# Kernel tuning notes

Measured on AMD Instinct MI355X. Metric: run time of the kernel, lower is better.

Reference implementation:

```python
"""Hybrid bidirectional encoder layer (Griffin-style parallel branches with learned gates).

Each layer (pre-RMSNorm, plain residual adds):
  x = x + 1/2 * SwiGLU_1(RMSNorm(x))                       # macaron half-step FFN
  h = RMSNorm(x); p = h @ W_in                               # ONE combined input projection
     columns of p: [c_q | c_kv | k_rope | x_rec | g_rec | gate_attn | gate_rec]
  y_attn = MLA(c_q, c_kv, k_rope) @ W_o_attn                # bidirectional multi-head latent attention
  y_rec  = (gelu(g_rec) * (LRU_fwd + LRU_bwd)(conv(x_rec))) @ W_o_rec   # bidirectional RG-LRU
  x = x + (sigmoid(gate_attn)*y_attn + sigmoid(gate_rec)*y_rec) @ W_out
  x = x + 1/2 * SwiGLU_2(RMSNorm(x))                       # macaron half-step FFN
Final RMSNorm.

Inputs: x_prompt (BATCH, SEQ, D_MODEL), x_sample (DEC_BATCH, DEC_SEQ, D_MODEL), weights with a
leading DEPTH axis. Outputs: (y_prompt (BATCH, SEQ, D_MODEL), y_sample (DEC_BATCH, DEC_SEQ, D_MODEL)).
"""
import jax, jax.numpy as jnp
from jax import lax
import numpy as np

D_MODEL = 2048
BATCH = 1
SEQ = 8192
DEPTH = 1
DEC_BATCH = 4
DEC_SEQ = 8192

N_HEADS = 16
QK_NOPE_DIM = 128
QK_ROPE_DIM = 64
V_HEAD_DIM = 128
Q_LORA_RANK = 512
KV_LORA_RANK = 512
ROPE_BASE = 10000.0
Q_BLOCK = 128
LRU_WIDTH = D_MODEL
LRU_BLOCKS = 16
LRU_BLOCK_W = LRU_WIDTH // LRU_BLOCKS
CONV_WIDTH = 4
CONV_LEFT = 2
LRU_C = 8.0
D_FF = ((8 * D_MODEL // 3 + 255) // 256) * 256
RMS_EPS = 1e-6
N_IN = Q_LORA_RANK + KV_LORA_RANK + QK_ROPE_DIM + 2 * LRU_WIDTH + 2 * D_MODEL
SPLIT_POINTS = tuple(int(v) for v in np.cumsum(
    [Q_LORA_RANK, KV_LORA_RANK, QK_ROPE_DIM, LRU_WIDTH, LRU_WIDTH]))


def rms_norm(x, g):
    xf = x.astype(jnp.float32)
    y = xf * lax.rsqrt(jnp.mean(xf * xf, axis=-1, keepdims=True) + RMS_EPS)
    return (y * g.astype(jnp.float32)).astype(x.dtype)


def swiglu_ffn(x, g, w_gate, w_up, w_down):
    h = rms_norm(x, g)
    return (jax.nn.silu(h @ w_gate) * (h @ w_up)) @ w_down


def rope_tables(seq_len, dtype):
    pos = jnp.arange(seq_len, dtype=jnp.float32)
    inv_freq = ROPE_BASE ** (-jnp.arange(0, QK_ROPE_DIM, 2, dtype=jnp.float32) / QK_ROPE_DIM)
    ang = pos[:, None] * inv_freq[None, :]
    return jnp.cos(ang).astype(dtype), jnp.sin(ang).astype(dtype)


def apply_rope(x, cos, sin):
    half = QK_ROPE_DIM // 2
    x1, x2 = x[..., :half], x[..., half:]
    return jnp.concatenate([x1 * cos - x2 * sin, x2 * cos + x1 * sin], axis=-1)


def mla_attention(q_nope, q_pe, k_nope, k_pe, v):
    B, S = q_nope.shape[0], q_nope.shape[1]
    nq = S // Q_BLOCK
    scale = (QK_NOPE_DIM + QK_ROPE_DIM) ** -0.5
    qn = q_nope.reshape(B, nq, Q_BLOCK, N_HEADS, QK_NOPE_DIM).transpose(1, 0, 2, 3, 4)
    qp = q_pe.reshape(B, nq, Q_BLOCK, N_HEADS, QK_ROPE_DIM).transpose(1, 0, 2, 3, 4)

    def block(args):
        qn_b, qp_b = args
        s = (jnp.einsum('bqhd,bkhd->bhqk', qn_b, k_nope)
             + jnp.einsum('bqhr,bkr->bhqk', qp_b, k_pe)).astype(jnp.float32) * scale
        p = jax.nn.softmax(s, axis=-1).astype(v.dtype)
        return jnp.einsum('bhqk,bkhd->bqhd', p, v)

    o = lax.map(block, (qn, qp))
    return o.transpose(1, 0, 2, 3, 4).reshape(B, S, N_HEADS * V_HEAD_DIM)


def centred_depthwise_conv(x, w, b):
    S = x.shape[1]
    xp = jnp.pad(x, ((0, 0), (CONV_LEFT, CONV_WIDTH - 1 - CONV_LEFT), (0, 0)))
    y = b
    for k in range(CONV_WIDTH):
        y = y + xp[:, k:k + S] * w[k]
    return y


def _lin_combine(e1, e2):
    a1, b1 = e1
    a2, b2 = e2
    return a1 * a2, a2 * b1 + b2


def rglru_direction(xc, w_a, b_a, w_i, b_i, lam, reverse):
    B, S, W = xc.shape
    xb = xc.reshape(B, S, LRU_BLOCKS, LRU_BLOCK_W)
    r = jax.nn.sigmoid((jnp.einsum('bsnk,nkj->bsnj', xb, w_a).reshape(B, S, W) + b_a).astype(jnp.float32))
    i = jax.nn.sigmoid((jnp.einsum('bsnk,nkj->bsnj', xb, w_i).reshape(B, S, W) + b_i).astype(jnp.float32))
    log_a = -LRU_C * r * jax.nn.softplus(-lam.astype(jnp.float32))
    a = jnp.exp(log_a)
    u = jnp.sqrt(-jnp.expm1(2.0 * log_a)) * (i * xc.astype(jnp.float32))
    _, h = lax.associative_scan(_lin_combine, (a, u), axis=1, reverse=reverse)
    return h


def gated_parallel_mixer(x, mix_norm, w_in, q_norm, w_uq, kv_norm, w_ukv, w_o_attn,
                         conv_w, conv_b, rg_w_a, rg_b_a, rg_w_i, rg_b_i, rg_lambda,
                         w_o_rec, w_out):
    B, S, _ = x.shape
    h = rms_norm(x, mix_norm)
    proj = h @ w_in
    c_q, c_kv, k_pe, x_rec, g_rec, gates = jnp.split(proj, SPLIT_POINTS, axis=-1)

    q = (rms_norm(c_q, q_norm) @ w_uq).reshape(B, S, N_HEADS, QK_NOPE_DIM + QK_ROPE_DIM)
    q_nope, q_pe = q[..., :QK_NOPE_DIM], q[..., QK_NOPE_DIM:]
    kv = (rms_norm(c_kv, kv_norm) @ w_ukv).reshape(B, S, N_HEADS, QK_NOPE_DIM + V_HEAD_DIM)
    k_nope, v = kv[..., :QK_NOPE_DIM], kv[..., QK_NOPE_DIM:]
    cos, sin = rope_tables(S, x.dtype)
    q_pe = apply_rope(q_pe, cos[:, None, :], sin[:, None, :])
    k_pe = apply_rope(k_pe, cos, sin)
    y_attn = mla_attention(q_nope, q_pe, k_nope, k_pe, v) @ w_o_attn

    xc = centred_depthwise_conv(x_rec, conv_w, conv_b)
    h_rec = (rglru_direction(xc, rg_w_a[0], rg_b_a[0], rg_w_i[0], rg_b_i[0], rg_lambda[0], False)
             + rglru_direction(xc, rg_w_a[1], rg_b_a[1], rg_w_i[1], rg_b_i[1], rg_lambda[1], True))
    y_rec = (jax.nn.gelu(g_rec) * h_rec.astype(x.dtype)) @ w_o_rec

    g_attn, g_r = jnp.split(jax.nn.sigmoid(gates), 2, axis=-1)
    return (g_attn * y_attn + g_r * y_rec) @ w_out


def encoder(x, ffn1_norm, ffn1_w_gate, ffn1_w_up, ffn1_w_down,
            mix_norm, w_in, q_norm, w_uq, kv_norm, w_ukv, w_o_attn,
            conv_w, conv_b, rg_w_a, rg_b_a, rg_w_i, rg_b_i, rg_lambda, w_o_rec, w_out,
            ffn2_norm, ffn2_w_gate, ffn2_w_up, ffn2_w_down, final_norm):
    for l in range(DEPTH):
        x = x + 0.5 * swiglu_ffn(x, ffn1_norm[l], ffn1_w_gate[l], ffn1_w_up[l], ffn1_w_down[l])
        x = x + gated_parallel_mixer(
            x, mix_norm[l], w_in[l], q_norm[l], w_uq[l], kv_norm[l], w_ukv[l], w_o_attn[l],
            conv_w[l], conv_b[l], rg_w_a[l], rg_b_a[l], rg_w_i[l], rg_b_i[l], rg_lambda[l],
            w_o_rec[l], w_out[l])
        x = x + 0.5 * swiglu_ffn(x, ffn2_norm[l], ffn2_w_gate[l], ffn2_w_up[l], ffn2_w_down[l])
    return rms_norm(x, final_norm)


def setup_inputs(seed: int = 0) -> dict:
    key = jax.random.key(seed)
    ks = jax.random.split(key, 32)
    f32 = jnp.float32

    def nrm(k, shape, fan_in):
        return jax.random.normal(k, shape, f32) * (fan_in ** -0.5)

    def gain(k, shape):
        return 1.0 + 0.02 * jax.random.normal(k, shape, f32)

    def bias(k, shape):
        return 0.02 * jax.random.normal(k, shape, f32)

    L = DEPTH
    u = jax.random.uniform(ks[20], (L, 2, LRU_WIDTH), f32, minval=0.9, maxval=0.999)
    s = u ** (1.0 / LRU_C)
    rg_lambda = jnp.log(s) - jnp.log1p(-s)
    return {
        "x_prompt": jax.random.normal(ks[0], (BATCH, SEQ, D_MODEL), f32),
        "x_sample": jax.random.normal(ks[1], (DEC_BATCH, DEC_SEQ, D_MODEL), f32),
        "ffn1_norm": gain(ks[2], (L, D_MODEL)),
        "ffn1_w_gate": nrm(ks[3], (L, D_MODEL, D_FF), D_MODEL),
        "ffn1_w_up": nrm(ks[4], (L, D_MODEL, D_FF), D_MODEL),
        "ffn1_w_down": nrm(ks[5], (L, D_FF, D_MODEL), D_FF),
        "mix_norm": gain(ks[6], (L, D_MODEL)),
        "w_in": nrm(ks[7], (L, D_MODEL, N_IN), D_MODEL),
        "q_norm": gain(ks[8], (L, Q_LORA_RANK)),
        "w_uq": nrm(ks[9], (L, Q_LORA_RANK, N_HEADS * (QK_NOPE_DIM + QK_ROPE_DIM)), Q_LORA_RANK),
        "kv_norm": gain(ks[10], (L, KV_LORA_RANK)),
        "w_ukv": nrm(ks[11], (L, KV_LORA_RANK, N_HEADS * (QK_NOPE_DIM + V_HEAD_DIM)), KV_LORA_RANK),
        "w_o_attn": nrm(ks[12], (L, N_HEADS * V_HEAD_DIM, D_MODEL), N_HEADS * V_HEAD_DIM),
        "conv_w": nrm(ks[13], (L, CONV_WIDTH, LRU_WIDTH), CONV_WIDTH),
        "conv_b": bias(ks[14], (L, LRU_WIDTH)),
        "rg_w_a": nrm(ks[15], (L, 2, LRU_BLOCKS, LRU_BLOCK_W, LRU_BLOCK_W), LRU_BLOCK_W),
        "rg_b_a": bias(ks[16], (L, 2, LRU_WIDTH)),
        "rg_w_i": nrm(ks[17], (L, 2, LRU_BLOCKS, LRU_BLOCK_W, LRU_BLOCK_W), LRU_BLOCK_W),
        "rg_b_i": bias(ks[18], (L, 2, LRU_WIDTH)),
        "rg_lambda": rg_lambda,
        "w_o_rec": nrm(ks[19], (L, LRU_WIDTH, D_MODEL), LRU_WIDTH),
        "w_out": nrm(ks[21], (L, D_MODEL, D_MODEL), D_MODEL),
        "ffn2_norm": gain(ks[22], (L, D_MODEL)),
        "ffn2_w_gate": nrm(ks[23], (L, D_MODEL, D_FF), D_MODEL),
        "ffn2_w_up": nrm(ks[24], (L, D_MODEL, D_FF), D_MODEL),
        "ffn2_w_down": nrm(ks[25], (L, D_FF, D_MODEL), D_FF),
        "final_norm": gain(ks[26], (D_MODEL,)),
    }


def reference(x_prompt, x_sample, ffn1_norm, ffn1_w_gate, ffn1_w_up, ffn1_w_down,
              mix_norm, w_in, q_norm, w_uq, kv_norm, w_ukv, w_o_attn,
              conv_w, conv_b, rg_w_a, rg_b_a, rg_w_i, rg_b_i, rg_lambda, w_o_rec, w_out,
              ffn2_norm, ffn2_w_gate, ffn2_w_up, ffn2_w_down, final_norm):
    y_prompt = encoder(x_prompt, ffn1_norm, ffn1_w_gate, ffn1_w_up, ffn1_w_down,
                       mix_norm, w_in, q_norm, w_uq, kv_norm, w_ukv, w_o_attn,
                       conv_w, conv_b, rg_w_a, rg_b_a, rg_w_i, rg_b_i, rg_lambda, w_o_rec, w_out,
                       ffn2_norm, ffn2_w_gate, ffn2_w_up, ffn2_w_down, final_norm)
    y_sample = encoder(x_sample, ffn1_norm, ffn1_w_gate, ffn1_w_up, ffn1_w_down,
                       mix_norm, w_in, q_norm, w_uq, kv_norm, w_ukv, w_o_attn,
                       conv_w, conv_b, rg_w_a, rg_b_a, rg_w_i, rg_b_i, rg_lambda, w_o_rec, w_out,
                       ffn2_norm, ffn2_w_gate, ffn2_w_up, ffn2_w_down, final_norm)
    return (y_prompt, y_sample)
```

## Files before the change

### kernel.hip

```cpp
#include <hip/hip_runtime.h>
#include <hip/hip_cooperative_groups.h>
#include <cstdio>
#include <cstdint>
namespace cg = cooperative_groups;

#ifndef MK_ONE_LAUNCH
#define MK_ONE_LAUNCH 1
#endif
#ifndef PH_MASK
#define PH_MASK 0xffffffffu
#endif
#define PHM(k) (((PH_MASK) >> (k)) & 1u)
#define LAUNDER_IDS int tidx_ = wv_ * 64 + (int)__builtin_amdgcn_mbcnt_hi(~0u, __builtin_amdgcn_mbcnt_lo(~0u, 0u)), bidx_ = blockIdx.x; asm volatile("" : "+v"(tidx_), "+s"(bidx_))

#define LAS __attribute__((address_space(3)))
typedef unsigned short bf16_t;
typedef short bf16x8 __attribute__((ext_vector_type(8)));
typedef short s16x4 __attribute__((ext_vector_type(4)));
typedef float f32x4 __attribute__((ext_vector_type(4)));
typedef float f32x2 __attribute__((ext_vector_type(2)));
typedef float f32x16 __attribute__((ext_vector_type(16)));
typedef unsigned u32x4 __attribute__((ext_vector_type(4)));
typedef unsigned u32x2 __attribute__((ext_vector_type(2)));

constexpr int DM = 2048, SEQ = 8192, NSEQ = 5, MTOT = NSEQ * SEQ, DFF = 5632;
constexpr int NIN = 9280, NINP = 9472;
constexpr int NQ = 3072, NKV = 4096;
constexpr int C_CQ = 0, C_CKV = 512, C_KPE = 1024, C_XREC = 1088, C_GREC = 3136, C_GA = 5184, C_GR = 7232;
constexpr float RMS_EPS = 1e-6f;
constexpr float QSCALE = 0.07216878364870322f * 1.4426950408889634f;

constexpr size_t MiB = 1u << 20;
constexpr size_t WS_COS = 0, WS_SIN = 1 * MiB, WS_C8 = 2 * MiB, WS_CTL = 3 * MiB, CTL_BYTES = 16384;
constexpr size_t WS_W1GU = 4 * MiB, WS_W1D = 48 * MiB, WS_W2GU = 70 * MiB, WS_W2D = 114 * MiB, WS_WIN = 136 * MiB, WS_WUQ = 173 * MiB,
                 WS_WUKV = 176 * MiB, WS_WOA = 180 * MiB, WS_WOR = 188 * MiB, WS_WOUT = 196 * MiB, WS_WG = 204 * MiB;
constexpr size_t WS_H = 206 * MiB, WS_ACT = 366 * MiB;
constexpr size_t WS_PROJ = 366 * MiB, WS_CQN = 514 * MiB, WS_CKVN = 522 * MiB, WS_KPE = 530 * MiB, WS_XC = 532 * MiB, WS_MERGED = 532 * MiB,
                 WS_Q = 564 * MiB, WS_KV = 612 * MiB, WS_T1 = 564 * MiB, WS_AF = 676 * MiB, WS_UF = 740 * MiB, WS_AB = 804 * MiB, WS_UB = 868 * MiB,
                 WS_ATTO = 932 * MiB, WS_YG = 964 * MiB, WS_AGGA = 996 * MiB, WS_AGGB = 1000 * MiB, WS_CARRY = 1004 * MiB, WS_END = 1008 * MiB;

constexpr int LDS_BYTES = 135168;
constexpr int NPH = 44;

__device__ __forceinline__ float bf2f(unsigned b) { return __uint_as_float(b << 16); }
__device__ __forceinline__ unsigned cvt_pk_bf16(float lo, float hi) { unsigned r; asm volatile("v_cvt_pk_bf16_f32 %0, %1, %2" : "=v"(r) : "v"(lo), "v"(hi)); return r; }
__device__ __forceinline__ float fsigmoid(float x) { return __builtin_amdgcn_rcpf(1.0f + __expf(-x)); }
// ... 5 lines not shown
    v += __int_as_float(__builtin_amdgcn_ds_swizzle(__float_as_int(v), 0x401f));
    auto rr = __builtin_amdgcn_permlane32_swap(__float_as_uint(v), __float_as_uint(v), false, false);
    return __uint_as_float(rr[0]) + __uint_as_float(rr[1]);
}
__device__ __forceinline__ float gelu_tanh(float x) {
    const float z = 0.7978845608028654f * (x + 0.044715f * x * x * x);
    const float e = __expf(2.0f * z);
    const float t = 1.0f - 2.0f * __builtin_amdgcn_rcpf(1.0f + e);
    return 0.5f * x * (1.0f + t);
}

namespace pg8 {
constexpr int BM = 256, BK = 64, HALF = 128, HTB = HALF * BK * 2, STAGE_BYTES = 8 * HTB, NXCD = 8, WGM = 4;
__host__ __device__ __forceinline__ int lds_byte(int r, int c) { const int st = (r >> 4) * 2 + (c >> 5), rr = r & 15, cc = c & 31, ob = rr * 64 + cc * 2; return st * 1024 + (ob ^ (((ob >> 9) & 1) << 5)); }
__host__ __device__ __forceinline__ void stage_rc(int b, int& R, int& C) { const int st = b / 1024, sb = b % 1024, swz = sb ^ (((sb >> 9) & 1) << 5); R = (st >> 1) * 16 + swz / 64; C = (st & 1) * 32 + (swz % 64) / 2; }
__host__ __device__ __forceinline__ int perm32(int rho) { const int n = rho >> 4, i = rho & 15; return 8 * (i >> 2) + 4 * n + (i & 3); }

struct Unit { int pm, pn; };
struct Gemm { const bf16_t* A; const bf16_t* Bt; };

struct StaticOrder {
    int nM, nN, nwg, G, c;
    __device__ void init(int M, int N, int G_, int c_) { nM = M / BM; nN = N / BM; nwg = nM * nN; G = G_; c = c_; }
    __device__ bool next(int i, Unit& u) const {
        const long L = (long)i * G + c; if (L >= nwg) return false;
        int wgid = (int)L; { const int q = nwg / NXCD, r = nwg % NXCD, xcd = wgid % NXCD, off = wgid / NXCD; wgid = (xcd < r ? xcd * (q + 1) : r * (q + 1) + (xcd - r) * q) + off; }
        const int nig = WGM * nN, gid = wgid / nig, fm = gid * WGM, gsz = (nM - fm) < WGM ? (nM - fm) : WGM;
        u.pm = fm + ((wgid % nig) % gsz); u.pn = (wgid % nig) / gsz; return true;
    }
};

template <class Epi, int GM, int GN, int GK, int LDA, int AMOD, int ASTRIDE>
__device__ __forceinline__ void gemm_phase(LAS unsigned char* lds, const Gemm g, const Epi& E, int wv_) {
    int tid_ = wv_ * 64 + (int)__builtin_amdgcn_mbcnt_hi(~0u, __builtin_amdgcn_mbcnt_lo(~0u, 0u)), bid_ = blockIdx.x; asm volatile("" : "+v"(tid_), "+s"(bid_));
    const int tid = tid_, wid = __builtin_amdgcn_readfirstlane(tid >> 6), lane = tid & 63, wr = wid >> 2, wc = wid & 3, fr = lane & 15, fq = lane >> 4;
    constexpr int K = GK, lda = LDA; int nt = K / BK; asm volatile("" : "+s"(nt));
    StaticOrder S; S.init(GM, GN, (int)gridDim.x, bid_);
    unsigned voffA[2], voffB[2];
#pragma unroll
    for (int i = 0; i < 2; ++i) { int R, C; stage_rc(tid * 16 + i * 8192, R, C); const int Rb = Epi::PERM ? ((R & ~31) + perm32(R & 31)) : R;
        voffA[i] = (unsigned)(R * lda + C) * 2u; voffB[i] = (unsigned)(Rb * K + C) * 2u; }
    const size_t kstep = (size_t)(BK * 2);
    const size_t hstepA = (size_t)HALF * lda * 2, tstepA = 2 * hstepA;
    const size_t hstepB = (size_t)HALF * K * 2, tstepB = 2 * hstepB;
    const unsigned ldsw = (unsigned)wid * 1024u;
    const int aoff = lds_byte(wr * 64 + fr, fq * 8), boff = lds_byte(wc * 32 + fr, fq * 8);
#define PG8_SA(b, h) (((b) * 2 + (h)) * HTB)
#define PG8_SB(b, h) ((4 + (b) * 2 + (h)) * HTB)
#define PG8_STAGE(bufoff, gbase, voff) do { _Pragma("unroll") for (int _i = 0; _i < 2; ++_i) \
        __builtin_amdgcn_global_load_lds((const unsigned*)((const char*)(gbase) + (voff)[_i]), (LAS unsigned*)(lds + (bufoff) + ldsw + _i * 8192), 16, 0, 0); } while (0)
#define PG8_LDA(dst, b, h) do { _Pragma("unroll") for (int m = 0; m < 4; ++m) _Pragma("unroll") for (int k = 0; k < 2; ++k) dst[m][k] = *(const LAS bf16x8*)(lds + PG8_SA(b, h) + aoff + m * 2048 + k * 1024); } while (0)
#define PG8_LDB(dst, b, h) do { _Pragma("unroll") for (int n = 0; n < 2; ++n) _Pragma("unroll") for (int k = 0; k < 2; ++k) dst[n][k] = *(const LAS bf16x8*)(lds + PG8_SB(b, h) + boff + n * 2048 + k * 1024); } while (0)
#define PG8_MMA(ai, bj, At, Bt) do { __builtin_amdgcn_s_setprio(1); _Pragma("unroll") for (int m = 0; m < 4; ++m) _Pragma("unroll") for (int n = 0; n < 2; ++n) _Pragma("unroll") for (int k = 0; k < 2; ++k) \
        acc[ai][bj][m][n] = __builtin_amdgcn_mfma_f32_16x16x32_bf16(Bt[n][k], At[m][k], acc[ai][bj][m][n], 0, 0, 0); __builtin_amdgcn_s_setprio(0); } while (0)
#define PG8_WAIT_V(n) asm volatile("s_waitcnt vmcnt(" #n ")" ::: "memory")
#define PG8_WAIT_L(n) asm volatile("s_waitcnt lgkmcnt(" #n ")" ::: "memory")
#define PG8_BAR __builtin_amdgcn_s_barrier()
#define PG8_SCHED __builtin_amdgcn_sched_barrier(0)
#define PG8_AOFF(pn) (AMOD ? (size_t)((pn) % (AMOD ? AMOD : 1)) * (size_t)ASTRIDE * 2 : (size_t)0)
    Unit cur, nxt; int ui = 0;
    if (!S.next(0, cur)) return;
    f32x4 acc[2][2][4][2];
#pragma unroll
    for (int a = 0; a < 2; ++a)
#pragma unroll
        for (int b = 0; b < 2; ++b)
#pragma unroll
// ... 184 lines not shown
struct EpiMerge {
    static constexpr bool PERM = true;
    const bf16_t* gate; int ldg; const bf16_t* T1; bf16_t* O;
    __device__ __forceinline__ void operator()(const Acc& acc, const Unit& u, int wr, int wc, int fr, int fq) const {
        const int row0 = u.pm * BM + wr * 64 + fr;
#pragma unroll
        for (int ai = 0; ai < 2; ++ai)
#pragma unroll
            for (int m = 0; m < 4; ++m) { const int row = row0 + ai * HALF + m * 16;
#pragma unroll
                for (int bj = 0; bj < 2; ++bj) { const int col0 = u.pn * BM + bj * HALF + wc * 32 + 8 * fq;
                    const u32x4 gw = *(const u32x4*)(gate + (size_t)row * ldg + col0); const u32x4 tw = *(const u32x4*)(T1 + (size_t)row * DM + col0);
                    f32x4 v0 = acc[ai][bj][m][0], v1 = acc[ai][bj][m][1];
                    const f32x4 t0 = {bf2f(tw.x & 0xffffu), bf2f(tw.x >> 16), bf2f(tw.y & 0xffffu), bf2f(tw.y >> 16)}, t1 = {bf2f(tw.z & 0xffffu), bf2f(tw.z >> 16), bf2f(tw.w & 0xffffu), bf2f(tw.w >> 16)};
                    v0[0] = t0[0] + v0[0] * fsigmoid(bf2f(gw.x & 0xffffu)); v0[1] = t0[1] + v0[1] * fsigmoid(bf2f(gw.x >> 16)); v0[2] = t0[2] + v0[2] * fsigmoid(bf2f(gw.y & 0xffffu)); v0[3] = t0[3] + v0[3] * fsigmoid(bf2f(gw.y >> 16));
                    v1[0] = t1[0] + v1[0] * fsigmoid(bf2f(gw.z & 0xffffu)); v1[1] = t1[1] + v1[1] * fsigmoid(bf2f(gw.z >> 16)); v1[2] = t1[2] + v1[2] * fsigmoid(bf2f(gw.w & 0xffffu)); v1[3] = t1[3] + v1[3] * fsigmoid(bf2f(gw.w >> 16));
                    u32x4 w; w.x = cvt_pk_bf16(v0[0], v0[1]); w.y = cvt_pk_bf16(v0[2], v0[3]); w.z = cvt_pk_bf16(v1[0], v1[1]); w.w = cvt_pk_bf16(v1[2], v1[3]);
                    *(u32x4*)(O + (size_t)row * DM + col0) = w; } asm volatile("" ::: "memory"); }
    }
};
}

namespace att {
constexpr int NW = 8, QBLK = 32, KVBLK = 64;
constexpr int LDQ = NQ, LDKV = NKV, LDO = DM;
constexpr int SLOT_K = 24576, SLOT_V = 16384, KR_OFF = 16384;
constexpr int OFF_K = 0, OFF_V = 3 * SLOT_K, OFF_WS = OFF_V + 3 * SLOT_V;
constexpr float THRL = 11.0f;
#define KNSWZ(row, colB) ((row) * 256 + ((colB) ^ (((row) & 15) << 4)))
#define KRSWZ(row, colB) ((row) * 128 + ((colB) ^ ((((row) >> 1) & 7) << 4)))
#define SBAR() __builtin_amdgcn_sched_barrier(0)
__device__ __forceinline__ int crow(int r, int hi) { return (r & 3) + 8 * (r >> 2) + 4 * hi; }

__device__ __forceinline__ void partialSM(f32x16& p0, f32x16& p1, float& m_reg, float& mn, float& alpha) {
    float pmax = p0[0];
#pragma unroll
    for (int r = 1; r < 16; ++r) pmax = fmaxf(pmax, p0[r]);
#pragma unroll
    for (int r = 0; r < 16; ++r) pmax = fmaxf(pmax, p1[r]);
    { auto rr = __builtin_amdgcn_permlane32_swap(__float_as_uint(pmax), __float_as_uint(pmax), false, false);
      pmax = fmaxf(__uint_as_float(rr[0]), __uint_as_float(rr[1])); }
    if (__builtin_expect(__all(pmax - m_reg <= THRL), 1)) { mn = m_reg; alpha = 1.f; }
    else { mn = fmaxf(m_reg, pmax); alpha = __builtin_amdgcn_exp2f(m_reg - mn); m_reg = mn; }
#pragma unroll
    for (int r = 0; r < 16; ++r) p0[r] = p0[r] - mn;
#pragma unroll
    for (int r = 0; r < 16; ++r) p1[r] = p1[r] - mn;
#pragma unroll
    for (int r = 0; r < 16; ++r) p0[r] = __builtin_amdgcn_exp2f(p0[r]);
}
__device__ __forceinline__ void finishSM(f32x16& p0, f32x16& p1, float alpha, float& l_reg, bf16x8& pa0, bf16x8& pa1, bf16x8& pa2, bf16x8& pa3) {
#pragma unroll
    for (int r = 0; r < 16; ++r) p1[r] = __builtin_amdgcn_exp2f(p1[r]);
    float ps = 0;
#pragma unroll
    for (int r = 0; r < 16; ++r) ps += p0[r];
#pragma unroll
    for (int r = 0; r < 16; ++r) ps += p1[r];
    { auto rr = __builtin_amdgcn_permlane32_swap(__float_as_uint(ps), __float_as_uint(ps), false, false);
      ps = __uint_as_float(rr[0]) + __uint_as_float(rr[1]); }
    l_reg = l_reg * alpha + ps;
#define PK4(P, BASE, OUT) do { unsigned a0 = cvt_pk_bf16(P[BASE + 0], P[BASE + 1]), a1 = cvt_pk_bf16(P[BASE + 2], P[BASE + 3]);   \
    unsigned b0 = cvt_pk_bf16(P[BASE + 4], P[BASE + 5]), b1 = cvt_pk_bf16(P[BASE + 6], P[BASE + 7]);                              \
    auto r0 = __builtin_amdgcn_permlane32_swap(a0, b0, false, false); auto r1 = __builtin_amdgcn_permlane32_swap(a1, b1, false, false); \
    u32x4 w = {r0[0], r1[0], r0[1], r1[1]}; OUT = *reinterpret_cast<bf16x8*>(&w); } while (0)
    PK4(p0, 0, pa0); PK4(p0, 8, pa1); PK4(p1, 0, pa2); PK4(p1, 8, pa3);
#undef PK4
}
__device__ __forceinline__ void qkt(f32x16& p0, f32x16& p1, const char* Kn, const bf16x8* qr, int r32, int hi) {
    const char* Kr = Kn + KR_OFF;
    p0 = f32x16{}; p1 = f32x16{};
    __builtin_amdgcn_s_setprio(1);
#pragma unroll
    for (int d0 = 0; d0 < 8; ++d0) { const int cb = (d0 * 16 + hi * 8) * 2;
        const bf16x8 b0 = *reinterpret_cast<const bf16x8*>(Kn + KNSWZ(r32, cb));
        const bf16x8 b1 = *reinterpret_cast<const bf16x8*>(Kn + KNSWZ(32 + r32, cb));
        p0 = __builtin_amdgcn_mfma_f32_32x32x16_bf16(b0, qr[d0], p0, 0, 0, 0);
        p1 = __builtin_amdgcn_mfma_f32_32x32x16_bf16(b1, qr[d0], p1, 0, 0, 0); }
#pragma unroll
    for (int d0 = 0; d0 < 4; ++d0) { const int cb = (d0 * 16 + hi * 8) * 2;
        const bf16x8 b0 = *reinterpret_cast<const bf16x8*>(Kr + KRSWZ(r32, cb));
        const bf16x8 b1 = *reinterpret_cast<const bf16x8*>(Kr + KRSWZ(32 + r32, cb));
        p0 = __builtin_amdgcn_mfma_f32_32x32x16_bf16(b0, qr[8 + d0], p0, 0, 0, 0);
        p1 = __builtin_amdgcn_mfma_f32_32x32x16_bf16(b1, qr[8 + d0], p1, 0, 0, 0); }
}
__device__ __forceinline__ int v_st(int k, int c) { const int kk = (k & ~0xC) | ((k & 4) << 1) | ((k & 8) >> 1); return ((kk >> 3) * 4 + (c >> 5)) * 512 + ((kk & 7) * 32 + (c & 31)) * 2; }
__device__ __forceinline__ int v_rd_base(int lane) { return ((lane & 3) << 3) | (((lane >> 2) & 3) << 6) | (((lane >> 4) & 1) << 5) | (((lane >> 5) & 1) << 8); }
constexpr int v_rd_off(int d0, int ks, int half) { return d0 * 512 + ks * 4096 + half * 2048; }
template <int OFF> __device__ __forceinline__ s16x4 tr_read(int vb) {
    s16x4 r; asm volatile("ds_read_b64_tr_b16 %0, %1 offset:%2" : "=&v"(r) : "v"(vb), "i"(OFF) : "memory"); return r;
}
template <int D0> __device__ __forceinline__ void pv_one(f32x16& od, int vb, bf16x8 pa0, bf16x8 pa1, bf16x8 pa2, bf16x8 pa3) {
    const s16x4 l0 = tr_read<v_rd_off(D0, 0, 0)>(vb), h0 = tr_read<v_rd_off(D0, 0, 1)>(vb), l1 = tr_read<v_rd_off(D0, 1, 0)>(vb), h1 = tr_read<v_rd_off(D0, 1, 1)>(vb);
    const s16x4 l2 = tr_read<v_rd_off(D0, 2, 0)>(vb), h2 = tr_read<v_rd_off(D0, 2, 1)>(vb), l3 = tr_read<v_rd_off(D0, 3, 0)>(vb), h3 = tr_read<v_rd_off(D0, 3, 1)>(vb);
    asm volatile("s_waitcnt lgkmcnt(0)" ::: "memory"); SBAR();
#define PK(L, H) (bf16x8){L[0], L[1], L[2], L[3], H[0], H[1], H[2], H[3]}
    od = __builtin_amdgcn_mfma_f32_32x32x16_bf16(pa0, PK(l0, h0), od, 0, 0, 0);
    od = __builtin_amdgcn_mfma_f32_32x32x16_bf16(pa1, PK(l1, h1), od, 0, 0, 0);
    od = __builtin_amdgcn_mfma_f32_32x32x16_bf16(pa2, PK(l2, h2), od, 0, 0, 0);
    od = __builtin_amdgcn_mfma_f32_32x32x16_bf16(pa3, PK(l3, h3), od, 0, 0, 0);
#undef PK
}
__device__ __forceinline__ void pv_d0(f32x16* o, int vb, bf16x8 pa0, bf16x8 pa1, bf16x8 pa2, bf16x8 pa3) {
    pv_one<0>(o[0], vb, pa0, pa1, pa2, pa3); pv_one<1>(o[1], vb, pa0, pa1, pa2, pa3); pv_one<2>(o[2], vb, pa0, pa1, pa2, pa3); pv_one<3>(o[3], vb, pa0, pa1, pa2, pa3);
}

__device__ __forceinline__ void attn_unit(const bf16_t* __restrict__ Qb, const bf16_t* __restrict__ Kn, const bf16_t* __restrict__ Vh, const bf16_t* __restrict__ Kr,
                                          bf16_t* __restrict__ Ob, int seq, char* lds, int wv_) { LAUNDER_IDS;
    const int tid = tidx_, wid = __builtin_amdgcn_readfirstlane(tid >> 6), lane = tid & 63, r32 = lane & 31, hi = lane >> 5;
    LAS unsigned char* lds3 = (LAS unsigned char*)lds;
    float* ws = (float*)(lds + OFF_WS) + wid * 64; float* li_l = ws; float* al_l = ws + 32;
    float m_reg = -1e30f, l_reg = 0; f32x16 o[4] = {}; bf16x8 qr[12];
    const bf16_t* Qw = Qb + (long)(wid * QBLK + r32) * LDQ + hi * 8;
#pragma unroll
    for (int d0 = 0; d0 < 12; ++d0) qr[d0] = *reinterpret_cast<const bf16x8*>(Qw + d0 * 16);
    unsigned gkn[2], gv[2], gkr;
#pragma unroll
    for (int i = 0; i < 2; ++i) { const int c = wid * 2 + i; const int row = c * 4 + (lane >> 4), slot = lane & 15; gkn[i] = (unsigned)(row * (LDKV * 2) + ((slot ^ (row & 15)) << 4));
        const int st = c * 2 + (lane >> 5), kk = (st >> 2) * 8 + ((lane & 31) >> 2), k = (kk & ~0xC) | ((kk & 4) << 1) | ((kk & 8) >> 1), col = (st & 3) * 32 + (lane & 3) * 8; gv[i] = (unsigned)(k * (LDKV * 2) + col * 2); }
    { const int row = wid * 8 + (lane >> 3), slot = lane & 7; gkr = (unsigned)(row * 128 + ((slot ^ ((row >> 1) & 7)) << 4)); }
    const int vb0 = (int)(uintptr_t)(lds + OFF_V) + v_rd_base(lane);
#define DMA(t, slot) do { const char* kt_ = (const char*)Kn + (size_t)(t) * (KVBLK * LDKV * 2); const char* vt_ = (const char*)Vh + (size_t)(t) * (KVBLK * LDKV * 2); const char* rt_ = (const char*)Kr + (size_t)(t) * (KVBLK * 128); \
    _Pragma("unroll") for (int i_ = 0; i_ < 2; ++i_) { \
      __builtin_amdgcn_global_load_lds((const unsigned*)(kt_ + gkn[i_]), (LAS unsigned*)(lds3 + OFF_K + (slot) * SLOT_K + (wid * 2 + i_) * 1024), 16, 0, 0); \
      __builtin_amdgcn_global_load_lds((const unsigned*)(vt_ + gv[i_]), (LAS unsigned*)(lds3 + OFF_V + (slot) * SLOT_V + (wid * 2 + i_) * 1024), 16, 0, 0); } \
    __builtin_amdgcn_global_load_lds((const unsigned*)(rt_ + gkr), (LAS unsigned*)(lds3 + OFF_K + (slot) * SLOT_K + KR_OFF + wid * 1024), 16, 0, 0); } while (0)
#define WAIT_BAR() asm volatile("s_waitcnt vmcnt(0) lgkmcnt(0)\n\ts_barrier" ::: "memory")
#define RESC(a) do { if (__any((a) < 1.f)) { if (hi == 0) al_l[r32] = (a); asm volatile("s_waitcnt lgkmcnt(0)" ::: "memory"); \
    _Pragma("unroll") for (int d = 0; d < 4; ++d) _Pragma("unroll") for (int r = 0; r < 16; ++r) o[d][r] *= al_l[crow(r, hi)]; } } while (0)
    f32x16 pA0, pA1, pB0, pB1; float mnA, mnB, alA, alB; bf16x8 pa0, pa1, pa2, pa3; const int NT = seq / KVBLK;
    DMA(0, 0); DMA(1, 1); WAIT_BAR();
    qkt(pA0, pA1, lds + OFF_K, qr, r32, hi); __builtin_amdgcn_s_setprio(0); partialSM(pA0, pA1, m_reg, mnA, alA);
    int s_prev = 0, s_cur = 1, s_next = 2;
#define ROT() do { const int t_ = s_prev; s_prev = s_cur; s_cur = s_next; s_next = t_; } while (0)
    for (int j = 1; j + 1 < NT; j += 2) {
        DMA(j + 1, s_next); SBAR();
        qkt(pB0, pB1, lds + OFF_K + s_cur * SLOT_K, qr, r32, hi);
        finishSM(pA0, pA1, alA, l_reg, pa0, pa1, pa2, pa3); __builtin_amdgcn_s_setprio(0); SBAR();
        pv_d0(o, vb0 + s_prev * SLOT_V, pa0, pa1, pa2, pa3); partialSM(pB0, pB1, m_reg, mnB, alB);
        RESC(alB); WAIT_BAR(); ROT();
        DMA(j + 2, s_next); SBAR();
        qkt(pA0, pA1, lds + OFF_K + s_cur * SLOT_K, qr, r32, hi);
        finishSM(pB0, pB1, alB, l_reg, pa0, pa1, pa2, pa3); __builtin_amdgcn_s_setprio(0); SBAR();
        pv_d0(o, vb0 + s_prev * SLOT_V, pa0, pa1, pa2, pa3); partialSM(pA0, pA1, m_reg, mnA, alA);
        RESC(alA); WAIT_BAR(); ROT();
    }
    SBAR(); qkt(pB0, pB1, lds + OFF_K + s_cur * SLOT_K, qr, r32, hi);
    finishSM(pA0, pA1, alA, l_reg, pa0, pa1, pa2, pa3); __builtin_amdgcn_s_setprio(0); SBAR();
    pv_d0(o, vb0 + s_prev * SLOT_V, pa0, pa1, pa2, pa3); partialSM(pB0, pB1, m_reg, mnB, alB);
    RESC(alB);
    finishSM(pB0, pB1, alB, l_reg, pa0, pa1, pa2, pa3); __builtin_amdgcn_s_setprio(0); SBAR();
    pv_d0(o, vb0 + s_cur * SLOT_V, pa0, pa1, pa2, pa3);
    if (hi == 0) li_l[r32] = l_reg; asm volatile("s_waitcnt lgkmcnt(0)" ::: "memory");
    float rli[16];
#pragma unroll
    for (int r = 0; r < 16; ++r) rli[r] = __builtin_amdgcn_rcpf(li_l[crow(r, hi)]);
    bf16_t* Ow = Ob + (long)(wid * QBLK) * LDO;
#pragma unroll
    for (int r = 0; r < 16; ++r) { const int orow = crow(r, hi);
#pragma unroll
        for (int d0 = 0; d0 < 4; ++d0) Ow[(long)orow * LDO + d0 * 32 + r32] = (bf16_t)(cvt_pk_bf16(o[d0][r] * rli[r], 0.f) & 0xffffu); }
    WAIT_BAR();
#undef DMA
#undef WAIT_BAR
#undef RESC
#undef ROT
}
}


#define XB_TMO      128
#define XB_XCNT(j)  (256  + 64 * (j))
#define XB_XSUB(j)  (1280 + 64 * (j))
#define XB_XGEN(j)  (2304 + 64 * (j))
#define XB_TOP      3328
#define XB_TOPGEN   3392
#define XCD_BAR_WORDS 3456
#define XB_SPIN_CAP (1u << 22)
__device__ __forceinline__ unsigned xb_ld(unsigned* p)              { return __hip_atomic_load(p, __ATOMIC_RELAXED, __HIP_MEMORY_SCOPE_AGENT); }
__device__ __forceinline__ unsigned xb_add(unsigned* p, unsigned v) { return __hip_atomic_fetch_add(p, v, __ATOMIC_RELAXED, __HIP_MEMORY_SCOPE_AGENT); }
__device__ __forceinline__ unsigned xb_xcc_id() { return (unsigned)__builtin_amdgcn_s_getreg((3 << 11) | 20) & 0xFu; }
#define XB_SPIN(cond, bar) do { unsigned _sp = 0; while (cond) { __builtin_amdgcn_s_sleep(1); \
// ... 92 lines not shown
#pragma unroll
    for (int j = 0; j < 8; ++j) { s0 += (v0[j].x * v0[j].x + v0[j].y * v0[j].y) + (v0[j].z * v0[j].z + v0[j].w * v0[j].w); s1 += (v1[j].x * v1[j].x + v1[j].y * v1[j].y) + (v1[j].z * v1[j].z + v1[j].w * v1[j].w); }
    const float r0 = rsqrtf(wave_sum(s0) * (1.f / DM) + RMS_EPS), r1 = rsqrtf(wave_sum(s1) * (1.f / DM) + RMS_EPS);
#pragma unroll
    for (int j = 0; j < 8; ++j) { const f32x4 gg = gr[64 * j]; xr0[64 * j] = v0[j] * r0 * gg; xr1[64 * j] = v1[j] * r1 * gg; }
}

__device__ __forceinline__ void phase_prologue(const Args& a, LAS unsigned char* lds, int wv_) { LAUNDER_IDS;
    const int tid = tidx_, lane = tid & 63, wave = tid >> 6;
    unsigned char* ws = a.ws;
    LAS float* scr = (LAS float*)(lds + wave * 16384);
    const int gw = bidx_ * 8 + wave, NGW = gridDim.x * 8;
    constexpr int I_GU = (DM / 64) * (DFF / 32), I_D = (DFF / 64) * (DM / 32), I_IN = (DM / 64) * (NIN / 32), I_UQ = (512 / 64) * (NQ / 32), I_UKV = (512 / 64) * (NKV / 32),
                  I_SQ = (DM / 64) * (DM / 32), I_G = 64 * 8;
    constexpr int NITEMS = 4 * I_GU + 2 * I_D + I_IN + I_UQ + I_UKV + 3 * I_SQ + I_G;
    for (int it = gw; it < NITEMS; it += NGW) {
        int r = it;
        if (r < I_GU) { transpose_item(a.in[3], DM, DFF, (bf16_t*)(ws + WS_W1GU), 1, 0, scr, r, lane); continue; } r -= I_GU;
        if (r < I_GU) { transpose_item(a.in[4], DM, DFF, (bf16_t*)(ws + WS_W1GU), 1, 128, scr, r, lane); continue; } r -= I_GU;
        if (r < I_GU) { transpose_item(a.in[23], DM, DFF, (bf16_t*)(ws + WS_W2GU), 1, 0, scr, r, lane); continue; } r -= I_GU;
        if (r < I_GU) { transpose_item(a.in[24], DM, DFF, (bf16_t*)(ws + WS_W2GU), 1, 128, scr, r, lane); continue; } r -= I_GU;
        if (r < I_D) { transpose_item(a.in[5], DFF, DM, (bf16_t*)(ws + WS_W1D), 0, 0, scr, r, lane); continue; } r -= I_D;
        if (r < I_D) { transpose_item(a.in[25], DFF, DM, (bf16_t*)(ws + WS_W2D), 0, 0, scr, r, lane); continue; } r -= I_D;
        if (r < I_IN) { transpose_item(a.in[7], DM, NIN, (bf16_t*)(ws + WS_WIN), 2, 0, scr, r, lane); continue; } r -= I_IN;
        if (r < I_UQ) { transpose_item(a.in[9], 512, NQ, (bf16_t*)(ws + WS_WUQ), 3, 0, scr, r, lane); continue; } r -= I_UQ;
        if (r < I_UKV) { transpose_item(a.in[11], 512, NKV, (bf16_t*)(ws + WS_WUKV), 0, 0, scr, r, lane); continue; } r -= I_UKV;
        if (r < I_SQ) { transpose_item(a.in[12], DM, DM, (bf16_t*)(ws + WS_WOA), 0, 0, scr, r, lane); continue; } r -= I_SQ;
        if (r < I_SQ) { transpose_item(a.in[20], DM, DM, (bf16_t*)(ws + WS_WOR), 0, 0, scr, r, lane); continue; } r -= I_SQ;
        if (r < I_SQ) { transpose_item(a.in[21], DM, DM, (bf16_t*)(ws + WS_WOUT), 0, 0, scr, r, lane); continue; } r -= I_SQ;
        { const int mat = r >> 3, sub = r & 7, type = mat & 1, db = mat >> 1;
          transpose_item((type ? a.in[17] : a.in[15]) + (size_t)db * 128 * 128, 128, 128, (bf16_t*)(ws + WS_WG), 0, mat * 128, scr, sub, lane); }
    }
    { const int gt = bidx_ * 512 + tid, NT = gridDim.x * 512; u32x4* p = (u32x4*)((bf16_t*)(ws + WS_WIN) + (size_t)NIN * DM);
      for (int i = gt; i < (NINP - NIN) * DM / 8; i += NT) p[i] = (u32x4){0u, 0u, 0u, 0u}; }
    { const int gt = bidx_ * 512 + tid, NT = gridDim.x * 512; float* cosT = (float*)(ws + WS_COS); float* sinT = (float*)(ws + WS_SIN); float* c8 = (float*)(ws + WS_C8);
      for (int i = gt; i < SEQ * 32; i += NT) { const int pos = i >> 5, j = i & 31; const float inv = powf(10000.0f, -(float)(2 * j) / 64.0f); const float ang = (float)pos * inv; cosT[i] = cosf(ang); sinT[i] = sinf(ang); }
      for (int i = gt; i < 2 * DM; i += NT) { const float l = a.in[19][i]; const float sp = (-l > 20.f) ? -l : log1pf(expf(-l)); c8[i] = 8.0f * sp; } }
    for (int m = 2 * gw; m < MTOT; m += 2 * NGW) { const float* xr = m < SEQ ? a.in[0] + (size_t)m * DM : a.in[1] + (size_t)(m - SEQ) * DM;
        rms_row2_bf16(xr, xr + DM, a.in[2], (bf16_t*)(ws + WS_H) + (size_t)m * DM, (bf16_t*)(ws + WS_H) + (size_t)(m + 1) * DM, lane); }
}

__device__ __forceinline__ void phase_norm(const Args& a, const float* g, int wv_) { LAUNDER_IDS;
    const int lane = tidx_ & 63, gw = bidx_ * 8 + (tidx_ >> 6), NGW = gridDim.x * 8;
    for (int m = 2 * gw; m < MTOT; m += 2 * NGW) rms_row2_bf16(a.out + (size_t)m * DM, a.out + (size_t)(m + 1) * DM, g, (bf16_t*)(a.ws + WS_H) + (size_t)m * DM, (bf16_t*)(a.ws + WS_H) + (size_t)(m + 1) * DM, lane);
}
__device__ __forceinline__ void phase_final_norm(const Args& a, int wv_) { LAUNDER_IDS;
    const int lane = tidx_ & 63, gw = bidx_ * 8 + (tidx_ >> 6), NGW = gridDim.x * 8;
    for (int m = 2 * gw; m < MTOT; m += 2 * NGW) rms_row2_f32_inplace(a.out + (size_t)m * DM, a.out + (size_t)(m + 1) * DM, a.in[26], lane);
}

__device__ __forceinline__ void phase_small(const Args& a, int wv_) { LAUNDER_IDS;
    unsigned char* ws = a.ws; const int tid = tidx_, lane = tid & 63, gw = bidx_ * 8 + (tid >> 6), NGW = gridDim.x * 8;
    const bf16_t* proj = (const bf16_t*)(ws + WS_PROJ);
    for (int row = gw; row < SEQ; row += NGW) {
        const u32x4 wq = *(const u32x4*)(proj + (size_t)row * NINP + C_CQ + lane * 8), wk = *(const u32x4*)(proj + (size_t)row * NINP + C_CKV + lane * 8);
        const unsigned pw = *(const unsigned*)(proj + (size_t)row * NINP + C_KPE + 2 * (lane & 31));
        const f32x4 gq0 = *(const f32x4*)(a.in[8] + lane * 8), gq1 = *(const f32x4*)(a.in[8] + lane * 8 + 4), gk0 = *(const f32x4*)(a.in[10] + lane * 8), gk1 = *(const f32x4*)(a.in[10] + lane * 8 + 4);
        const float c = ((const float*)(ws + WS_COS))[row * 32 + (lane & 31)], sn = ((const float*)(ws + WS_SIN))[row * 32 + (lane & 31)];
        float vq[8] = {bf2f(wq.x & 0xffffu), bf2f(wq.x >> 16), bf2f(wq.y & 0xffffu), bf2f(wq.y >> 16), bf2f(wq.z & 0xffffu), bf2f(wq.z >> 16), bf2f(wq.w & 0xffffu), bf2f(wq.w >> 16)};
        float vk[8] = {bf2f(wk.x & 0xffffu), bf2f(wk.x >> 16), bf2f(wk.y & 0xffffu), bf2f(wk.y >> 16), bf2f(wk.z & 0xffffu), bf2f(wk.z >> 16), bf2f(wk.w & 0xffffu), bf2f(wk.w >> 16)};
        float sq = 0.f, sk = 0.f;
#pragma unroll
        for (int j = 0; j < 8; ++j) { sq += vq[j] * vq[j]; sk += vk[j] * vk[j]; }
        const float rq = rsqrtf(wave_sum(sq) * (1.f / 512.f) + RMS_EPS), rk = rsqrtf(wave_sum(sk) * (1.f / 512.f) + RMS_EPS);
        u32x4 oq, ok;
        oq.x = cvt_pk_bf16(vq[0] * rq * gq0.x, vq[1] * rq * gq0.y); oq.y = cvt_pk_bf16(vq[2] * rq * gq0.z, vq[3] * rq * gq0.w); oq.z = cvt_pk_bf16(vq[4] * rq * gq1.x, vq[5] * rq * gq1.y); oq.w = cvt_pk_bf16(vq[6] * rq * gq1.z, vq[7] * rq * gq1.w);
        ok.x = cvt_pk_bf16(vk[0] * rk * gk0.x, vk[1] * rk * gk0.y); ok.y = cvt_pk_bf16(vk[2] * rk * gk0.z, vk[3] * rk * gk0.w); ok.z = cvt_pk_bf16(vk[4] * rk * gk1.x, vk[5] * rk * gk1.y); ok.w = cvt_pk_bf16(vk[6] * rk * gk1.z, vk[7] * rk * gk1.w);
        *(u32x4*)((bf16_t*)(ws + WS_CQN) + (size_t)row * 512 + lane * 8) = oq; *(u32x4*)((bf16_t*)(ws + WS_CKVN) + (size_t)row * 512 + lane * 8) = ok;
        if (lane < 32) { const float x1 = bf2f(pw & 0xffffu), x2 = bf2f(pw >> 16); *(unsigned*)((bf16_t*)(ws + WS_KPE) + (size_t)row * 64 + 2 * lane) = cvt_pk_bf16(x1 * c - x2 * sn, x2 * c + x1 * sn); }
    }
    const int gt = bidx_ * 512 + tid, NT = gridDim.x * 512; bf16_t* xc = (bf16_t*)(ws + WS_XC);
    for (int i = gt; i < (SEQ / 4) * (DM / 8); i += NT) {
        const int r0 = (i >> 8) * 4, c0 = (i & 255) * 8;
        u32x4 xr[7];
#pragma unroll
        for (int k = 0; k < 7; ++k) { const int t = r0 + k - 2; xr[k] = (t >= 0 && t < SEQ) ? *(const u32x4*)(proj + (size_t)t * NINP + C_XREC + c0) : (u32x4){0u, 0u, 0u, 0u}; }
        f32x4 wlo[4], whi[4];
#pragma unroll
        for (int k = 0; k < 4; ++k) { wlo[k] = *(const f32x4*)(a.in[13] + k * DM + c0); whi[k] = *(const f32x4*)(a.in[13] + k * DM + c0 + 4); }
        const f32x4 b0 = *(const f32x4*)(a.in[14] + c0), b1 = *(const f32x4*)(a.in[14] + c0 + 4);
#pragma unroll
        for (int r = 0; r < 4; ++r) { f32x4 lo = b0, hi = b1;
#pragma unroll
            for (int k = 0; k < 4; ++k) { const u32x4 w = xr[r + k];
                lo += (f32x4){bf2f(w.x & 0xffffu), bf2f(w.x >> 16), bf2f(w.y & 0xffffu), bf2f(w.y >> 16)} * wlo[k]; hi += (f32x4){bf2f(w.z & 0xffffu), bf2f(w.z >> 16), bf2f(w.w & 0xffffu), bf2f(w.w >> 16)} * whi[k]; }
            u32x4 o; o.x = cvt_pk_bf16(lo[0], lo[1]); o.y = cvt_pk_bf16(lo[2], lo[3]); o.z = cvt_pk_bf16(hi[0], hi[1]); o.w = cvt_pk_bf16(hi[2], hi[3]);
            *(u32x4*)(xc + (size_t)(r0 + r) * DM + c0) = o; }
    }
}

__device__ __forceinline__ void phase_scan1(const Args& a, int wv_) { LAUNDER_IDS;
    unsigned char* ws = a.ws; const int tid = tidx_;
    for (int it = bidx_; it < 1024; it += gridDim.x) {
        const int half = it & 1, dir = (it >> 1) & 1, c = it >> 2, ch = half * 1024 + tid * 2;
        const bf16_t* A = (const bf16_t*)(ws + (dir ? WS_AB : WS_AF)) + ch; const bf16_t* U = (const bf16_t*)(ws + (dir ? WS_UB : WS_UF)) + ch;
        f32x2 P = {1.f, 1.f}, Hh = {0.f, 0.f};
        unsigned awv[32], uwv[32];
#pragma unroll
        for (int i = 0; i < 32; ++i) { const int t = dir ? (c * 32 + 31 - i) : (c * 32 + i); awv[i] = *(const unsigned*)(A + (size_t)t * DM); uwv[i] = *(const unsigned*)(U + (size_t)t * DM); }
#pragma unroll
        for (int i = 0; i < 32; ++i) { const unsigned aw = awv[i], uw = uwv[i];
            const f32x2 av = {1.0f - bf2f(aw & 0xffffu), 1.0f - bf2f(aw >> 16)}, uv = {bf2f(uw & 0xffffu), bf2f(uw >> 16)}; Hh = av * Hh + uv; P = P * av; }
        *(f32x2*)((float*)(ws + WS_AGGA) + (size_t)(dir * 256 + c) * DM + ch) = P; *(f32x2*)((float*)(ws + WS_AGGB) + (size_t)(dir * 256 + c) * DM + ch) = Hh;
    }
}
__device__ __forceinline__ void phase_scan15(const Args& a, LAS unsigned char* lds, int wv_) { LAUNDER_IDS;
    if (bidx_ >= 32) return;
    unsigned char* ws = a.ws; const int tid = tidx_, seg = tid >> 6, cpl = tid & 63, idx = bidx_ * 64 + cpl, dir = idx >> 10, ch = (idx & 1023) * 2;
    const float* GA = (const float*)(ws + WS_AGGA) + (size_t)dir * 256 * DM + ch; const float* GB = (const float*)(ws + WS_AGGB) + (size_t)dir * 256 * DM + ch; float* CR = (float*)(ws + WS_CARRY) + (size_t)dir * 256 * DM + ch;
// ... 149 lines not shown
```

Baseline: 11.96 ms.

## Micro-tweak lane-id asm, first-tile softmax max, and faster rope/softplus tables

Replaces lane-id builtins with inline asm, and specialises the first attention tile's softmax so the running max starts at zero and the subtraction is skipped when the max is zero. The RoPE and softplus tables now use hardware exp2/sin/cos intrinsics and a series approximation in place of powf/cosf/log1pf. Zero constants are laundered through asm to change codegen. These target small scalar overheads in setup and in the attention inner loop, at the cost of some accuracy in the tables and extra branches in the softmax.

After: 11.94 ms. Within noise of the previous version (-0.2%).

```diff
diff --git a/kernel.hip b/kernel.hip
--- a/kernel.hip
+++ b/kernel.hip
@@ -11,7 +11,8 @@
 #define PH_MASK 0xffffffffu
 #endif
 #define PHM(k) (((PH_MASK) >> (k)) & 1u)
-#define LAUNDER_IDS int tidx_ = wv_ * 64 + (int)__builtin_amdgcn_mbcnt_hi(~0u, __builtin_amdgcn_mbcnt_lo(~0u, 0u)), bidx_ = blockIdx.x; asm volatile("" : "+v"(tidx_), "+s"(bidx_))
+#define LANE_ID_ASM(l) asm volatile("v_mbcnt_lo_u32_b32 %0, -1, 0\n\tv_mbcnt_hi_u32_b32 %0, -1, %0" : "=v"(l))
+#define LAUNDER_IDS int tidx_; LANE_ID_ASM(tidx_); tidx_ += wv_ * 64; int bidx_ = blockIdx.x; asm volatile("" : "+s"(bidx_))
 
 #define LAS __attribute__((address_space(3)))
 typedef unsigned short bf16_t;
@@ -83,7 +84,7 @@
 
 template <class Epi, int GM, int GN, int GK, int LDA, int AMOD, int ASTRIDE>
 __device__ __forceinline__ void gemm_phase(LAS unsigned char* lds, const Gemm g, const Epi& E, int wv_) {
-    int tid_ = wv_ * 64 + (int)__builtin_amdgcn_mbcnt_hi(~0u, __builtin_amdgcn_mbcnt_lo(~0u, 0u)), bid_ = blockIdx.x; asm volatile("" : "+v"(tid_), "+s"(bid_));
+    int tid_; LANE_ID_ASM(tid_); tid_ += wv_ * 64; int bid_ = blockIdx.x; asm volatile("" : "+s"(bid_));
     const int tid = tid_, wid = __builtin_amdgcn_readfirstlane(tid >> 6), lane = tid & 63, wr = wid >> 2, wc = wid & 3, fr = lane & 15, fq = lane >> 4;
     constexpr int K = GK, lda = LDA; int nt = K / BK; asm volatile("" : "+s"(nt));
     StaticOrder S; S.init(GM, GN, (int)gridDim.x, bid_);
@@ -334,6 +335,7 @@
 #define SBAR() __builtin_amdgcn_sched_barrier(0)
 __device__ __forceinline__ int crow(int r, int hi) { return (r & 3) + 8 * (r >> 2) + 4 * hi; }
 
+template <bool FIRST>
 __device__ __forceinline__ void partialSM(f32x16& p0, f32x16& p1, float& m_reg, float& mn, float& alpha) {
     float pmax = p0[0];
 #pragma unroll
@@ -342,12 +344,14 @@
     for (int r = 0; r < 16; ++r) pmax = fmaxf(pmax, p1[r]);
     { auto rr = __builtin_amdgcn_permlane32_swap(__float_as_uint(pmax), __float_as_uint(pmax), false, false);
       pmax = fmaxf(__uint_as_float(rr[0]), __uint_as_float(rr[1])); }
-    if (__builtin_expect(__all(pmax - m_reg <= THRL), 1)) { mn = m_reg; alpha = 1.f; }
+    if (FIRST) { mn = (fabsf(pmax) <= THRL) ? 0.f : pmax; m_reg = mn; alpha = 1.f; }
+    else if (__builtin_expect(__all(pmax - m_reg <= THRL), 1)) { mn = m_reg; alpha = 1.f; }
     else { mn = fmaxf(m_reg, pmax); alpha = __builtin_amdgcn_exp2f(m_reg - mn); m_reg = mn; }
-#pragma unroll
-    for (int r = 0; r < 16; ++r) p0[r] = p0[r] - mn;
-#pragma unroll
-    for (int r = 0; r < 16; ++r) p1[r] = p1[r] - mn;
+    if (!__builtin_expect(__all(mn == 0.f), 1)) {
+#pragma unroll
+        for (int r = 0; r < 16; ++r) p0[r] = p0[r] - mn;
+#pragma unroll
+        for (int r = 0; r < 16; ++r) p1[r] = p1[r] - mn; }
 #pragma unroll
     for (int r = 0; r < 16; ++r) p0[r] = __builtin_amdgcn_exp2f(p0[r]);
 }
@@ -412,7 +416,7 @@
     const int tid = tidx_, wid = __builtin_amdgcn_readfirstlane(tid >> 6), lane = tid & 63, r32 = lane & 31, hi = lane >> 5;
     LAS unsigned char* lds3 = (LAS unsigned char*)lds;
     float* ws = (float*)(lds + OFF_WS) + wid * 64; float* li_l = ws; float* al_l = ws + 32;
-    float m_reg = -1e30f, l_reg = 0; f32x16 o[4] = {}; bf16x8 qr[12];
+    float m_reg = 0.f, l_reg = 0; f32x16 o[4] = {}; bf16x8 qr[12];
     const bf16_t* Qw = Qb + (long)(wid * QBLK + r32) * LDQ + hi * 8;
 #pragma unroll
     for (int d0 = 0; d0 < 12; ++d0) qr[d0] = *reinterpret_cast<const bf16x8*>(Qw + d0 * 16);
@@ -432,24 +436,24 @@
     _Pragma("unroll") for (int d = 0; d < 4; ++d) _Pragma("unroll") for (int r = 0; r < 16; ++r) o[d][r] *= al_l[crow(r, hi)]; } } while (0)
     f32x16 pA0, pA1, pB0, pB1; float mnA, mnB, alA, alB; bf16x8 pa0, pa1, pa2, pa3; const int NT = seq / KVBLK;
     DMA(0, 0); DMA(1, 1); WAIT_BAR();
-    qkt(pA0, pA1, lds + OFF_K, qr, r32, hi); __builtin_amdgcn_s_setprio(0); partialSM(pA0, pA1, m_reg, mnA, alA);
+    qkt(pA0, pA1, lds + OFF_K, qr, r32, hi); __builtin_amdgcn_s_setprio(0); partialSM<true>(pA0, pA1, m_reg, mnA, alA);
     int s_prev = 0, s_cur = 1, s_next = 2;
 #define ROT() do { const int t_ = s_prev; s_prev = s_cur; s_cur = s_next; s_next = t_; } while (0)
     for (int j = 1; j + 1 < NT; j += 2) {
         DMA(j + 1, s_next); SBAR();
         qkt(pB0, pB1, lds + OFF_K + s_cur * SLOT_K, qr, r32, hi);
         finishSM(pA0, pA1, alA, l_reg, pa0, pa1, pa2, pa3); __builtin_amdgcn_s_setprio(0); SBAR();
-        pv_d0(o, vb0 + s_prev * SLOT_V, pa0, pa1, pa2, pa3); partialSM(pB0, pB1, m_reg, mnB, alB);
+        pv_d0(o, vb0 + s_prev * SLOT_V, pa0, pa1, pa2, pa3); partialSM<false>(pB0, pB1, m_reg, mnB, alB);
         RESC(alB); WAIT_BAR(); ROT();
         DMA(j + 2, s_next); SBAR();
         qkt(pA0, pA1, lds + OFF_K + s_cur * SLOT_K, qr, r32, hi);
         finishSM(pB0, pB1, alB, l_reg, pa0, pa1, pa2, pa3); __builtin_amdgcn_s_setprio(0); SBAR();
-        pv_d0(o, vb0 + s_prev * SLOT_V, pa0, pa1, pa2, pa3); partialSM(pA0, pA1, m_reg, mnA, alA);
+        pv_d0(o, vb0 + s_prev * SLOT_V, pa0, pa1, pa2, pa3); partialSM<false>(pA0, pA1, m_reg, mnA, alA);
         RESC(alA); WAIT_BAR(); ROT();
     }
     SBAR(); qkt(pB0, pB1, lds + OFF_K + s_cur * SLOT_K, qr, r32, hi);
     finishSM(pA0, pA1, alA, l_reg, pa0, pa1, pa2, pa3); __builtin_amdgcn_s_setprio(0); SBAR();
-    pv_d0(o, vb0 + s_prev * SLOT_V, pa0, pa1, pa2, pa3); partialSM(pB0, pB1, m_reg, mnB, alB);
+    pv_d0(o, vb0 + s_prev * SLOT_V, pa0, pa1, pa2, pa3); partialSM<false>(pB0, pB1, m_reg, mnB, alB);
     RESC(alB);
     finishSM(pB0, pB1, alB, l_reg, pa0, pa1, pa2, pa3); __builtin_amdgcn_s_setprio(0); SBAR();
     pv_d0(o, vb0 + s_cur * SLOT_V, pa0, pa1, pa2, pa3);
@@ -608,10 +612,17 @@
           transpose_item((type ? a.in[17] : a.in[15]) + (size_t)db * 128 * 128, 128, 128, (bf16_t*)(ws + WS_WG), 0, mat * 128, scr, sub, lane); }
     }
     { const int gt = bidx_ * 512 + tid, NT = gridDim.x * 512; u32x4* p = (u32x4*)((bf16_t*)(ws + WS_WIN) + (size_t)NIN * DM);
-      for (int i = gt; i < (NINP - NIN) * DM / 8; i += NT) p[i] = (u32x4){0u, 0u, 0u, 0u}; }
+      unsigned z = 0u; asm volatile("" : "+v"(z));
+      for (int i = gt; i < (NINP - NIN) * DM / 8; i += NT) p[i] = (u32x4){z, z, z, z}; }
     { const int gt = bidx_ * 512 + tid, NT = gridDim.x * 512; float* cosT = (float*)(ws + WS_COS); float* sinT = (float*)(ws + WS_SIN); float* c8 = (float*)(ws + WS_C8);
-      for (int i = gt; i < SEQ * 32; i += NT) { const int pos = i >> 5, j = i & 31; const float inv = powf(10000.0f, -(float)(2 * j) / 64.0f); const float ang = (float)pos * inv; cosT[i] = cosf(ang); sinT[i] = sinf(ang); }
-      for (int i = gt; i < 2 * DM; i += NT) { const float l = a.in[19][i]; const float sp = (-l > 20.f) ? -l : log1pf(expf(-l)); c8[i] = 8.0f * sp; } }
+      for (int i = gt; i < SEQ * 32; i += NT) { const int pos = i >> 5, j = i & 31;
+          const float inv = __builtin_amdgcn_exp2f(-(float)j * 0.41524101186092029f);
+          const float ang = (float)pos * inv;
+          const double t = (double)ang * 0.15915494309189535; const float fr = (float)(t - __builtin_floor(t));
+          cosT[i] = __builtin_amdgcn_cosf(fr); sinT[i] = __builtin_amdgcn_sinf(fr); }
+      for (int i = gt; i < 2 * DM; i += NT) { const float l = a.in[19][i]; const float x = __expf(-l);
+          const float ser = x * (1.0f - x * (0.5f - x * (0.33333334f - x * (0.25f - x * 0.2f))));
+          const float sp = (-l > 20.f) ? -l : (x < 0.05f ? ser : __logf(1.0f + x)); c8[i] = 8.0f * sp; } }
     for (int m = 2 * gw; m < MTOT; m += 2 * NGW) { const float* xr = m < SEQ ? a.in[0] + (size_t)m * DM : a.in[1] + (size_t)(m - SEQ) * DM;
         rms_row2_bf16(xr, xr + DM, a.in[2], (bf16_t*)(ws + WS_H) + (size_t)m * DM, (bf16_t*)(ws + WS_H) + (size_t)(m + 1) * DM, lane); }
 }
@@ -648,9 +659,9 @@
     const int gt = bidx_ * 512 + tid, NT = gridDim.x * 512; bf16_t* xc = (bf16_t*)(ws + WS_XC);
     for (int i = gt; i < (SEQ / 4) * (DM / 8); i += NT) {
         const int r0 = (i >> 8) * 4, c0 = (i & 255) * 8;
-        u32x4 xr[7];
-#pragma unroll
-        for (int k = 0; k < 7; ++k) { const int t = r0 + k - 2; xr[k] = (t >= 0 && t < SEQ) ? *(const u32x4*)(proj + (size_t)t * NINP + C_XREC + c0) : (u32x4){0u, 0u, 0u, 0u}; }
+        u32x4 xr[7]; unsigned z = 0u; asm volatile("" : "+v"(z));
+#pragma unroll
+        for (int k = 0; k < 7; ++k) { const int t = r0 + k - 2; xr[k] = (t >= 0 && t < SEQ) ? *(const u32x4*)(proj + (size_t)t * NINP + C_XREC + c0) : (u32x4){z, z, z, z}; }
         f32x4 wlo[4], whi[4];
 #pragma unroll
         for (int k = 0; k < 4; ++k) { wlo[k] = *(const f32x4*)(a.in[13] + k * DM + c0); whi[k] = *(const f32x4*)(a.in[13] + k * DM + c0 + 4); }
```
